# Optimization experiments

Hardware: AMD Instinct MI355X
Metric: run time of the kernel (lower is better)

## Reference

```python
"""Hybrid streaming-encoder residual block (1 layer), parallel head groups.

Per layer:
  h   = RMSNorm_pre(x)
  p   = h @ w_in            one combined input projection, columns partitioned into
                            [sb_q | sb_k | sb_v | sb_gate | mla_c_q | mla_c_kv | mla_k_rope | mla_gate]
  o_A = stick-breaking attention (8 heads x 128, no positional encoding, strictly causal)
  o_B = multi-head latent attention (8 heads, low-rank q / kv latents, decoupled rotary key,
        block-causal chunk mask with CHUNK = 64)
  y   = concat(o_A * silu(sb_gate), o_B * silu(mla_gate)) @ w_out
  x   = x + RMSNorm_post(y)

Inputs:  x (BATCH, SEQ, D_MODEL) float32, positions (BATCH, SEQ) int32, per-layer weights
         stacked along a leading DEPTH axis.
Output:  (BATCH, SEQ, D_MODEL)
"""
import math
import jax, jax.numpy as jnp
from jax import lax
import numpy as np

D_MODEL = 2048
BATCH = 1
SEQ = 8192
DEPTH = 1

CHUNK = 64
Q_BLOCK = 128
EPS = 1e-6
SB_HEADS = 8
SB_HEAD_DIM = 128
SB_WIDTH = SB_HEADS * SB_HEAD_DIM
MLA_HEADS = 8
MLA_NOPE_DIM = 128
MLA_ROPE_DIM = 64
MLA_QK_DIM = MLA_NOPE_DIM + MLA_ROPE_DIM
MLA_V_DIM = 128
MLA_WIDTH = MLA_HEADS * MLA_V_DIM
Q_LORA_RANK = 512
KV_LORA_RANK = 256
ROPE_THETA = 10000.0
D_MIX = SB_WIDTH + MLA_WIDTH
IN_SPLITS = (SB_WIDTH, SB_WIDTH, SB_WIDTH, SB_WIDTH,
             Q_LORA_RANK, KV_LORA_RANK, MLA_ROPE_DIM, MLA_WIDTH)
D_IN = sum(IN_SPLITS)


def rms_norm(x, w):
    xf = x.astype(jnp.float32)
    y = xf * lax.rsqrt(jnp.mean(xf * xf, axis=-1, keepdims=True) + EPS)
    return (y * w.astype(jnp.float32)).astype(x.dtype)


def rope_tables(positions):
    inv_freq = ROPE_THETA ** (-jnp.arange(0, MLA_ROPE_DIM, 2, dtype=jnp.float32) / MLA_ROPE_DIM)
    ang = positions.astype(jnp.float32)[..., None] * inv_freq
    return jnp.cos(ang), jnp.sin(ang)


def apply_rope(x, cos, sin):
    x1, x2 = jnp.split(x.astype(jnp.float32), 2, axis=-1)
    out = jnp.concatenate([x1 * cos - x2 * sin, x2 * cos + x1 * sin], axis=-1)
    return out.astype(x.dtype)


def to_heads(t, n_heads):
    b, s, _ = t.shape
    return t.reshape(b, s, n_heads, -1).transpose(0, 2, 1, 3)


def from_heads(t):
    b, h, s, d = t.shape
    return t.transpose(0, 2, 1, 3).reshape(b, s, h * d)


def stick_breaking_attention(q, k, v):
    '''q, k, v: (B, H, S, D). A[t,s] = beta[t,s] * prod_{s<j<t} (1 - beta[t,j]), s < t.'''
    seq, d = q.shape[2], q.shape[3]
    scale = 1.0 / math.sqrt(d)
    outs = []
    for b0 in range(0, seq, Q_BLOCK):
        kl = b0 + Q_BLOCK
        z = jnp.einsum('bhqd,bhkd->bhqk', q[:, :, b0:kl], k[:, :, :kl]).astype(jnp.float32) * scale
        t_idx = b0 + jnp.arange(Q_BLOCK)[:, None]
        s_idx = jnp.arange(kl)[None, :]
        before = s_idx < t_idx
        log_keep = jnp.where(before, jax.nn.log_sigmoid(-z), 0.0)
        later = lax.cumsum(log_keep, axis=3, reverse=True) - log_keep
        a = jnp.where(before, jnp.exp(jax.nn.log_sigmoid(z) + later), 0.0)
        outs.append(jnp.einsum('bhqk,bhkd->bhqd', a.astype(v.dtype), v[:, :, :kl]))
    return jnp.concatenate(outs, axis=2)


def chunk_causal_softmax_attention(q, k, v):
    '''q, k: (B, H, S, Dqk); v: (B, H, S, Dv). Frame t reads frames of chunks <= chunk(t).'''
    seq, d = q.shape[2], q.shape[3]
    scale = 1.0 / math.sqrt(d)
    outs = []
    for b0 in range(0, seq, Q_BLOCK):
        kl = b0 + Q_BLOCK
        s_ = jnp.einsum('bhqd,bhkd->bhqk', q[:, :, b0:kl], k[:, :, :kl]).astype(jnp.float32) * scale
        t_chunk = (b0 + jnp.arange(Q_BLOCK))[:, None] // CHUNK
        s_chunk = jnp.arange(kl)[None, :] // CHUNK
        s_ = jnp.where(s_chunk <= t_chunk, s_, -jnp.inf)
        p = jax.nn.softmax(s_, axis=-1)
        outs.append(jnp.einsum('bhqk,bhkd->bhqd', p.astype(v.dtype), v[:, :, :kl]))
    return jnp.concatenate(outs, axis=2)


def hybrid_layer(x, cos, sin, pre_norm_w, w_in, q_norm_w, w_q_up, kv_norm_w, w_kv_up, w_out, post_norm_w):
    b, s, _ = x.shape
    h = rms_norm(x, pre_norm_w)
    proj = h @ w_in
    split_pts = tuple(int(i) for i in np.cumsum(IN_SPLITS)[:-1])
    sb_q, sb_k, sb_v, sb_gate, c_q, c_kv, k_rope, mla_gate = jnp.split(proj, split_pts, axis=-1)

    o_a = from_heads(stick_breaking_attention(to_heads(sb_q, SB_HEADS),
                                              to_heads(sb_k, SB_HEADS),
                                              to_heads(sb_v, SB_HEADS)))

    q_full = (rms_norm(c_q, q_norm_w) @ w_q_up).reshape(b, s, MLA_HEADS, MLA_QK_DIM)
    q_nope, q_rot = jnp.split(q_full, [MLA_NOPE_DIM], axis=-1)
    q_rot = apply_rope(q_rot, cos[:, :, None, :], sin[:, :, None, :])
    kv = (rms_norm(c_kv, kv_norm_w) @ w_kv_up).reshape(b, s, MLA_HEADS, MLA_NOPE_DIM + MLA_V_DIM)
    k_nope, v_mla = jnp.split(kv, [MLA_NOPE_DIM], axis=-1)
    k_rot = apply_rope(k_rope, cos, sin)
    k_rot = jnp.broadcast_to(k_rot[:, :, None, :], (b, s, MLA_HEADS, MLA_ROPE_DIM))
    q_mla = jnp.concatenate([q_nope, q_rot], axis=-1).transpose(0, 2, 1, 3)
    k_mla = jnp.concatenate([k_nope, k_rot], axis=-1).transpose(0, 2, 1, 3)
    o_b = from_heads(chunk_causal_softmax_attention(q_mla, k_mla, v_mla.transpose(0, 2, 1, 3)))

    mixed = jnp.concatenate([o_a * jax.nn.silu(sb_gate), o_b * jax.nn.silu(mla_gate)], axis=-1)
    y = mixed @ w_out
    return x + rms_norm(y, post_norm_w)


def setup_inputs(seed: int = 0) -> dict:
    key = jax.random.key(seed)
    ks = jax.random.split(key, 12)
    f32 = jnp.float32
    x = jax.random.normal(ks[0], (BATCH, SEQ, D_MODEL), f32)
    positions = jnp.broadcast_to(jnp.arange(SEQ, dtype=jnp.int32)[None, :], (BATCH, SEQ))
    pre_norm_w = 1.0 + 0.05 * jax.random.normal(ks[1], (DEPTH, D_MODEL), f32)
    w_in = jax.random.normal(ks[2], (DEPTH, D_MODEL, D_IN), f32) * D_MODEL ** -0.5
    q_norm_w = 1.0 + 0.05 * jax.random.normal(ks[3], (DEPTH, Q_LORA_RANK), f32)
    w_q_up = jax.random.normal(ks[4], (DEPTH, Q_LORA_RANK, MLA_HEADS * MLA_QK_DIM), f32) * Q_LORA_RANK ** -0.5
    kv_norm_w = 1.0 + 0.05 * jax.random.normal(ks[5], (DEPTH, KV_LORA_RANK), f32)
    w_kv_up = jax.random.normal(ks[6], (DEPTH, KV_LORA_RANK, MLA_HEADS * (MLA_NOPE_DIM + MLA_V_DIM)), f32) * KV_LORA_RANK ** -0.5
    w_out = jax.random.normal(ks[7], (DEPTH, D_MIX, D_MODEL), f32) * D_MIX ** -0.5
    post_norm_w = 1.0 + 0.05 * jax.random.normal(ks[8], (DEPTH, D_MODEL), f32)
    return {'x': x, 'positions': positions, 'pre_norm_w': pre_norm_w, 'w_in': w_in,
            'q_norm_w': q_norm_w, 'w_q_up': w_q_up, 'kv_norm_w': kv_norm_w, 'w_kv_up': w_kv_up,
            'w_out': w_out, 'post_norm_w': post_norm_w}


def reference(x, positions, pre_norm_w, w_in, q_norm_w, w_q_up, kv_norm_w, w_kv_up, w_out, post_norm_w):
    cos, sin = rope_tables(positions)
    for i in range(DEPTH):
        x = hybrid_layer(x, cos, sin, pre_norm_w[i], w_in[i], q_norm_w[i], w_q_up[i],
                         kv_norm_w[i], w_kv_up[i], w_out[i], post_norm_w[i])
    return x
```

## Files before the change

### kernel.hip

```cpp
#include <hip/hip_runtime.h>
#include <hip/hip_cooperative_groups.h>
#include <cstdio>
namespace cg = cooperative_groups;

#define DI __device__ __forceinline__
typedef unsigned short u16;
using bf16x8 = __attribute__((ext_vector_type(8))) short;
using f32x16 = __attribute__((ext_vector_type(16))) float;
using f32x4  = __attribute__((ext_vector_type(4))) float;
using f32x2  = __attribute__((ext_vector_type(2))) float;
using u32x4  = __attribute__((ext_vector_type(4))) unsigned;
using u32x2  = __attribute__((ext_vector_type(2))) unsigned;
typedef __bf16 bf16x2_t __attribute__((ext_vector_type(2)));

constexpr int S = 8192, DM = 2048, DIN = 5952, DINP = 6016;
constexpr float EPS = 1e-6f;

constexpr size_t OFF_XB    = 0;
constexpr size_t OFF_WINT  = OFF_XB   + (size_t)S * DM * 2;
constexpr size_t OFF_WQT   = OFF_WINT + (size_t)DINP * DM * 2;
constexpr size_t OFF_WKVT  = OFF_WQT  + (size_t)1536 * 512 * 2;
constexpr size_t OFF_WOT   = OFF_WKVT + (size_t)2048 * 256 * 2;
constexpr size_t OFF_RSTDX = OFF_WOT  + (size_t)2048 * 2048 * 2;
constexpr size_t OFF_COS   = OFF_RSTDX + (size_t)S * 4;
constexpr size_t OFF_SIN   = OFF_COS  + (size_t)S * 32 * 4;
constexpr size_t OFF_SBQ   = OFF_SIN  + (size_t)S * 32 * 4;
constexpr size_t OFF_SBK   = OFF_SBQ  + (size_t)S * 1024 * 2;
constexpr size_t OFF_SBVT  = OFF_SBK  + (size_t)S * 1024 * 2;
constexpr size_t OFF_GATE  = OFF_SBVT + (size_t)S * 1024 * 2;
constexpr size_t OFF_CQ    = OFF_GATE + (size_t)S * 2048 * 2;
constexpr size_t OFF_CKV   = OFF_CQ   + (size_t)S * 512 * 2;
constexpr size_t OFF_KROT  = OFF_CKV  + (size_t)S * 256 * 2;
constexpr size_t OFF_CQSS  = OFF_KROT + (size_t)S * 64 * 2;
constexpr size_t OFF_CKVSS = OFF_CQSS + (size_t)S * 8 * 4;
constexpr size_t OFF_QMLA  = OFF_CKVSS + (size_t)S * 4 * 4;
constexpr size_t OFF_KNOPE = OFF_QMLA + (size_t)S * 1536 * 2;
constexpr size_t OFF_MVT   = OFF_KNOPE + (size_t)S * 1024 * 2;
constexpr size_t OFF_YSS   = OFF_MVT  + (size_t)S * 1024 * 2;
constexpr size_t OFF_CTR   = OFF_YSS  + (size_t)S * 32 * 4;
constexpr size_t OFF_BAR   = OFF_CTR + 2048;
constexpr size_t WS_END    = OFF_BAR + 16384;
constexpr size_t OFF_MIXED = OFF_XB;
constexpr size_t OFF_PART  = OFF_WINT;
constexpr size_t PART_STRIDE = 65536 + 2048;
static_assert(256 * PART_STRIDE <= (size_t)DINP * DM * 2, "partials must fit in the dead w_in^T region");
constexpr size_t OFF_FLAG  = OFF_CTR + 64;
constexpr size_t OFF_Y     = OFF_SBQ;

constexpr int LDS_BYTES = 73728 + 256;
constexpr int LDS_BARST = 73728;

struct Params {
  const float* x; const int* pos; const float* pre_w; const float* w_in; const float* qn_w; const float* w_qup;
  const float* kvn_w; const float* w_kvup; const float* w_out; const float* post_w; float* out; unsigned char* ws;
};

DI unsigned pack2(float lo, float hi) { f32x2 v = {lo, hi}; bf16x2_t r = __builtin_convertvector(v, bf16x2_t); return __builtin_bit_cast(unsigned, r); }
DI float bflo(unsigned w) { return __uint_as_float(w << 16); }
DI float bfhi(unsigned w) { return __uint_as_float(w & 0xffff0000u); }
DI void store4bf(u16* dst, float a, float b, float c, float d) { u32x2 v = {pack2(a, b), pack2(c, d)}; *(u32x2*)dst = v; }
DI float xhalf_sum(float v) { auto rr = __builtin_amdgcn_permlane32_swap(__float_as_uint(v), __float_as_uint(v), false, false); return __uint_as_float(rr[0]) + __uint_as_float(rr[1]); }
DI float xhalf_max(float v) { auto rr = __builtin_amdgcn_permlane32_swap(__float_as_uint(v), __float_as_uint(v), false, false); return fmaxf(__uint_as_float(rr[0]), __uint_as_float(rr[1])); }
DI float xhalf_other(float v, int h) { auto rr = __builtin_amdgcn_permlane32_swap(__float_as_uint(v), __float_as_uint(v), false, false); return __uint_as_float(h ? rr[0] : rr[1]); }
DI float wave_sum(float v, int lane) {
#pragma unroll
  for (int o = 32; o > 0; o >>= 1) v += __int_as_float(__builtin_amdgcn_ds_bpermute((lane ^ o) << 2, __float_as_int(v)));
  return v;
}
DI int fresh_tid() { int t = threadIdx.x; asm volatile("" : "+v"(t)); return t; }
DI float silu(float v) { return v * __builtin_amdgcn_rcpf(1.f + __builtin_amdgcn_exp2f(-1.4426950408889634f * v)); }
DI void dma16(const void* gsrc, char* lds_wave_base) { __builtin_amdgcn_global_load_lds((const unsigned*)gsrc, (unsigned*)lds_wave_base, 16, 0, 0); }

template <int OFF> DI void ds_rd128(bf16x8& dst, unsigned addr) { asm volatile("ds_read_b128 %0, %1 offset:%2" : "=v"(dst) : "v"(addr), "i"(OFF)); }
template <int OFF> DI void ds_rd64(u32x2& dst, unsigned addr)  { asm volatile("ds_read_b64 %0, %1 offset:%2" : "=v"(dst) : "v"(addr), "i"(OFF)); }
template <int N> DI void lgkm_wait1(bf16x8& a) { asm volatile("s_waitcnt lgkmcnt(%1)" : "+v"(a) : "i"(N)); }
template <int N> DI void lgkm_wait2(bf16x8& a, bf16x8& b) { asm volatile("s_waitcnt lgkmcnt(%2)" : "+v"(a), "+v"(b) : "i"(N)); }
template <int N> DI void lgkm_wait2(u32x2& a, u32x2& b)   { asm volatile("s_waitcnt lgkmcnt(%2)" : "+v"(a), "+v"(b) : "i"(N)); }

DI u32x4 widen16(u32x2 a, u32x2 b) {
  auto r0 = __builtin_amdgcn_permlane32_swap(a[0], b[0], false, false);
  auto r1 = __builtin_amdgcn_permlane32_swap(a[1], b[1], false, false);
  u32x4 w = {r0[0], r1[0], r0[1], r1[1]};
  return w;
}

DI float vmax3(float a, float b, float c) { float r; asm("v_max3_f32 %0, %1, %2, %3" : "=v"(r) : "v"(a), "v"(b), "v"(c)); return r; }
DI float vmax3_first(float a, float b, float c) { float r; asm("s_nop 11\n\tv_max3_f32 %0, %1, %2, %3" : "=v"(r) : "v"(a), "v"(b), "v"(c)); return r; }
#define MFMA(a, b, c) __builtin_amdgcn_mfma_f32_32x32x16_bf16((a), (b), (c), 0, 0, 0)

constexpr int GM = 256, GN = 128, G_STAGE_B = 24576;
DI size_t kblk(int rows, int row, int k) { return ((size_t)(k >> 5) * rows + row) * 32 + (k & 31); }
template <bool SWAP>
DI void gemm_mainloop(f32x16 (&acc)[4][2], const u16* __restrict__ A, int lda, const u16* __restrict__ Bt, int ldb, int K, int m0, int n0, char* lds) {
  const int tid = fresh_tid(), wid = __builtin_amdgcn_readfirstlane(tid >> 6), lane = tid & 63, r32 = lane & 31, h = lane >> 5, wr = wid >> 1, wc = wid & 1;
#pragma unroll
  for (int a = 0; a < 4; ++a)
#pragma unroll
    for (int b = 0; b < 2; ++b)
#pragma unroll
      for (int r = 0; r < 16; ++r) acc[a][b][r] = 0.f;
  const int srow = wid * 16 + (lane >> 2);
  const int schunk = (lane & 3) ^ ((lane >> 4) & 3);
  const char* Ab = (const char*)(A + (size_t)m0 * 32);
  const char* Bb = (const char*)(Bt + (size_t)n0 * 32);
  const unsigned aoff = (unsigned)((srow * 32 + schunk * 8) * 2), boff = aoff;
  const size_t astage = (size_t)lda * 64, bstage = (size_t)ldb * 64;
  char* wbase = lds + wid * 1024 + lane * 16;
  u32x4 ra[4], rb[2];
#define G_LOAD(s_) do { const char* a_ = Ab + (size_t)(s_) * astage + aoff; const char* b_ = Bb + (size_t)(s_) * bstage + boff; \
    _Pragma("unroll") for (int i = 0; i < 4; ++i) ra[i] = *(const u32x4*)(a_ + i * 4096); \
    _Pragma("unroll") for (int i = 0; i < 2; ++i) rb[i] = *(const u32x4*)(b_ + i * 4096); } while (0)
#define G_WRITE(bufoff) do { \
    _Pragma("unroll") for (int i = 0; i < 4; ++i) *(u32x4*)(wbase + (bufoff) + i * 4096) = ra[i]; \
    _Pragma("unroll") for (int i = 0; i < 2; ++i) *(u32x4*)(wbase + (bufoff) + 16384 + i * 4096) = rb[i]; } while (0)
  const int nk = K >> 5;
  __syncthreads();
  G_LOAD(0); G_WRITE(0); G_LOAD(1);
  __syncthreads();
  const int swz = (r32 >> 2) & 3;
  const int arow = (wr * 128 + r32) * 64, brow = 16384 + (wc * 64 + r32) * 64;
  bf16x8 af[2][4], bfr[2][2];
#define F_READ(set, St_) do { const int co_ = ((2 * (set) + h) ^ swz) << 4; \
    _Pragma("unroll") for (int t = 0; t < 4; ++t) af[set][t] = *(const bf16x8*)((St_) + arow + t * 2048 + co_); \
    _Pragma("unroll") for (int t = 0; t < 2; ++t) bfr[set][t] = *(const bf16x8*)((St_) + brow + t * 2048 + co_); } while (0)
#define F_MMA(set) do { _Pragma("unroll") for (int mt = 0; mt < 4; ++mt) _Pragma("unroll") for (int nt = 0; nt < 2; ++nt) \
    acc[mt][nt] = SWAP ? MFMA(af[set][mt], bfr[set][nt], acc[mt][nt]) : MFMA(bfr[set][nt], af[set][mt], acc[mt][nt]); } while (0)
#pragma unroll 1
  for (int s_ = 0; s_ < nk; ++s_) {
    const int cur = (s_ & 1) * G_STAGE_B, nxt = G_STAGE_B - cur;
    const char* St = lds + cur;
    F_READ(0, St);
    __builtin_amdgcn_sched_barrier(0);
    if (s_ > 0) F_MMA(1);
    __builtin_amdgcn_sched_barrier(0);
    F_READ(1, St);
    if (s_ + 1 < nk) G_WRITE(nxt);
    if (s_ + 2 < nk) G_LOAD(s_ + 2);
    __builtin_amdgcn_sched_barrier(0);
    F_MMA(0);
    __builtin_amdgcn_sched_barrier(0);
    __syncthreads();
  }
  F_MMA(1);
#undef F_READ
#undef F_MMA
#undef G_LOAD
#undef G_WRITE
}

template <bool SILU, bool KB = false>
DI void store_strip(const f32x16 (&acc)[4][2], u16* base, int ld, int col0, int tok0, const float (&rs)[4], int r32, int h) {
#pragma unroll
  for (int mt = 0; mt < 4; ++mt) {
    u16* rowp = KB ? base + kblk(S, tok0 + mt * 32 + r32, col0) + 8 * h : base + (size_t)(tok0 + mt * 32 + r32) * ld + col0 + 8 * h;
    const size_t ntstep = KB ? (size_t)S * 32 : 32;
#pragma unroll
    for (int nt = 0; nt < 2; ++nt)
#pragma unroll
      for (int k = 0; k < 2; ++k) {
        u32x2 pk[2];
#pragma unroll
        for (int e = 0; e < 2; ++e) {
          const int g = 2 * k + e;
          float v0 = acc[mt][nt][4 * g] * rs[mt], v1 = acc[mt][nt][4 * g + 1] * rs[mt], v2 = acc[mt][nt][4 * g + 2] * rs[mt], v3 = acc[mt][nt][4 * g + 3] * rs[mt];
          if (SILU) { v0 = silu(v0); v1 = silu(v1); v2 = silu(v2); v3 = silu(v3); }
          pk[e][0] = pack2(v0, v1); pk[e][1] = pack2(v2, v3);
        }
        *(u32x4*)(rowp + nt * ntstep + 16 * k) = widen16(pk[0], pk[1]);
      }
    __builtin_amdgcn_sched_barrier(0);
  }
}
template <bool SILU>
DI void store_strip_rows(const f32x16 (&acc)[4][2], u16* base, int ld, int col0, int tok0, const float (&rs)[4], int r32, int h, char* lds, int wid, int lane) {
  char* wl = lds + wid * 16384;
#pragma unroll
  for (int mt = 0; mt < 4; ++mt) {
    const int row = mt * 32 + r32;
#pragma unroll
    for (int nt = 0; nt < 2; ++nt)
#pragma unroll
      for (int k = 0; k < 2; ++k) {
        u32x2 pk[2];
#pragma unroll
        for (int e = 0; e < 2; ++e) {
          const int g = 2 * k + e;
          float v0 = acc[mt][nt][4 * g] * rs[mt], v1 = acc[mt][nt][4 * g + 1] * rs[mt], v2 = acc[mt][nt][4 * g + 2] * rs[mt], v3 = acc[mt][nt][4 * g + 3] * rs[mt];
          if (SILU) { v0 = silu(v0); v1 = silu(v1); v2 = silu(v2); v3 = silu(v3); }
          pk[e][0] = pack2(v0, v1); pk[e][1] = pack2(v2, v3);
        }
        const int c = nt * 4 + 2 * k + h;
        *(u32x4*)(wl + row * 128 + ((c ^ (row & 7)) << 4)) = widen16(pk[0], pk[1]);
      }
    __builtin_amdgcn_sched_barrier(0);
  }
  const int rr = lane >> 3, c = lane & 7;
  u16* gp = base + (size_t)(tok0 + rr) * ld + col0 + c * 8;
#pragma unroll
  for (int i = 0; i < 16; ++i) {
    const int row = i * 8 + rr;
    const u32x4 v = *(const u32x4*)(wl + row * 128 + ((c ^ (row & 7)) << 4));
    *(u32x4*)(gp + (size_t)(i * 8) * ld) = v;
  }
}
DI void store_rope_strip(const f32x16 (&acc)[4][2], u16* base, int ld, int col0, int tok0, const float (&rs)[4], int r32, int h, const float* COS, const float* SIN) {
#pragma unroll
  for (int mt = 0; mt < 4; ++mt) {
    const int tok = tok0 + mt * 32 + r32;
    u16* rowp = base + (size_t)tok * ld + col0 + 4 * h;
#pragma unroll
    for (int g = 0; g < 4; ++g) {
      const f32x4 c = *(const f32x4*)(COS + (size_t)tok * 32 + 8 * g + 4 * h);
      const f32x4 s = *(const f32x4*)(SIN + (size_t)tok * 32 + 8 * g + 4 * h);
      float o1[4], o2[4];
#pragma unroll
      for (int i = 0; i < 4; ++i) {
        const float x1 = acc[mt][0][4 * g + i] * rs[mt], x2 = acc[mt][1][4 * g + i] * rs[mt];
        o1[i] = x1 * c[i] - x2 * s[i]; o2[i] = x2 * c[i] + x1 * s[i];
      }
      store4bf(rowp + 8 * g, o1[0], o1[1], o1[2], o1[3]);
      store4bf(rowp + 32 + 8 * g, o2[0], o2[1], o2[2], o2[3]);
      __builtin_amdgcn_sched_barrier(0);
    }
  }
}
DI void strip_sumsq(const f32x16 (&acc)[4][2], float* ss, int nslot, int slot, int tok0, const float (&rs)[4], int r32, int h) {
#pragma unroll
  for (int mt = 0; mt < 4; ++mt) {
    float s = 0.f;
#pragma unroll
    for (int nt = 0; nt < 2; ++nt)
#pragma unroll
      for (int r = 0; r < 16; ++r) { const float v = acc[mt][nt][r] * rs[mt]; s += v * v; }
    s = xhalf_sum(s);
    if (h == 0) ss[(size_t)(tok0 + mt * 32 + r32) * nslot + slot] = s;
  }
}
template <bool KVSS>
DI void store_strip_T(const f32x16 (&acc)[4][2], u16* baseT, int feat0, int tok0, const float* rsrc, int r32, int h) {
#pragma unroll
  for (int mt = 0; mt < 4; ++mt)
#pragma unroll
    for (int k = 0; k < 2; ++k) {
      f32x4 r4[2];
#pragma unroll
      for (int e = 0; e < 2; ++e) {
        const int tb = tok0 + mt * 32 + 8 * (2 * k + e) + 4 * h;
        if (KVSS) {
#pragma unroll
          for (int i = 0; i < 4; ++i) { const f32x4 a = *(const f32x4*)(rsrc + (size_t)(tb + i) * 4); r4[e][i] = rsqrtf(((a[0] + a[1]) + (a[2] + a[3])) * (1.f / 256.f) + EPS); }
        } else r4[e] = *(const f32x4*)(rsrc + tb);
      }
#pragma unroll
      for (int nt = 0; nt < 2; ++nt) {
        u32x2 pk[2];
#pragma unroll
        for (int e = 0; e < 2; ++e) {
          const int g = 2 * k + e;
          pk[e][0] = pack2(acc[mt][nt][4 * g] * r4[e][0], acc[mt][nt][4 * g + 1] * r4[e][1]);
          pk[e][1] = pack2(acc[mt][nt][4 * g + 2] * r4[e][2], acc[mt][nt][4 * g + 3] * r4[e][3]);
        }
        const u32x4 w_ = {pk[0][0], pk[0][1], pk[1][0], pk[1][1]};
        *(u32x4*)(baseT + (size_t)(feat0 + nt * 32 + r32) * S + tok0 + mt * 32 + 16 * k + 8 * h) = w_;
      }
    }
}

DI void p1_tile(const Params& p, int tm, int tn, char* lds) {
  unsigned char* ws = p.ws;
  const int wid = __builtin_amdgcn_readfirstlane(fresh_tid() >> 6), wr = wid >> 1, wc = wid & 1;
  const int m0 = tm * GM, n0 = tn * GN;
  const u16* A = (const u16*)(ws + OFF_XB); const u16* Bt = (const u16*)(ws + OFF_WINT);
  const float* rstdx = (const float*)(ws + OFF_RSTDX);
  const int tok0 = m0 + wr * 128;
  f32x16 acc[4][2];
  if (n0 >= 2048 && n0 < 3072) {
    gemm_mainloop<true>(acc, A, S, Bt, DINP, DM, m0, n0, lds);
    const int lane = fresh_tid() & 63, r32 = lane & 31, h = lane >> 5;
    store_strip_T<false>(acc, (u16*)(ws + OFF_SBVT), n0 - 2048 + wc * 64, tok0, rstdx, r32, h);
    return;
  }
  gemm_mainloop<false>(acc, A, S, Bt, DINP, DM, m0, n0, lds);
  const int lane = fresh_tid() & 63, r32 = lane & 31, h = lane >> 5;
  float rs[4];
#pragma unroll
  for (int mt = 0; mt < 4; ++mt) rs[mt] = rstdx[tok0 + mt * 32 + r32];
  const int fb = n0 + wc * 64;
  if (fb < 1024)      store_strip_rows<false>(acc, (u16*)(ws + OFF_SBQ), 1024, fb, tok0, rs, r32, h, lds, wid, lane);
  else if (fb < 2048) store_strip_rows<false>(acc, (u16*)(ws + OFF_SBK), 1024, fb - 1024, tok0, rs, r32, h, lds, wid, lane);
  else if (fb < 4096) store_strip_rows<true>(acc, (u16*)(ws + OFF_GATE), 2048, fb - 3072, tok0, rs, r32, h, lds, wid, lane);
  else if (fb < 4608) { store_strip<false, true>(acc, (u16*)(ws + OFF_CQ), 512, fb - 4096, tok0, rs, r32, h); strip_sumsq(acc, (float*)(ws + OFF_CQSS), 8, (fb - 4096) >> 6, tok0, rs, r32, h); }
  else if (fb < 4864) { store_strip<false, true>(acc, (u16*)(ws + OFF_CKV), 256, fb - 4608, tok0, rs, r32, h); strip_sumsq(acc, (float*)(ws + OFF_CKVSS), 4, (fb - 4608) >> 6, tok0, rs, r32, h); }
  else if (fb < 4928) store_rope_strip(acc, (u16*)(ws + OFF_KROT), 64, 0, tok0, rs, r32, h, (const float*)(ws + OFF_COS), (const float*)(ws + OFF_SIN));
  else if (fb < DIN)  store_strip_rows<true>(acc, (u16*)(ws + OFF_GATE), 2048, 1024 + fb - 4928, tok0, rs, r32, h, lds, wid, lane);
}

DI void p2_q_tile(const Params& p, int tm, int tn, char* lds) {
  unsigned char* ws = p.ws;
  const int wid = __builtin_amdgcn_readfirstlane(fresh_tid() >> 6), wr = wid >> 1, wc = wid & 1;
  const int m0 = tm * GM, n0 = tn * GN, tok0 = m0 + wr * 128;
// ... 29 lines not shown
#pragma unroll
    for (int mt = 0; mt < 4; ++mt) rs[mt] = kv_rstd(sskv, tok0 + mt * 32 + r32);
    store_strip_rows<false>(acc, (u16*)(ws + OFF_KNOPE), 1024, hd * 128 + wc * 64, tok0, rs, r32, h, lds, wid, lane);
  }
}

DI void p4_tile(const Params& p, int tm, int tn, char* lds) {
  unsigned char* ws = p.ws;
  const int wid = __builtin_amdgcn_readfirstlane(fresh_tid() >> 6), wr = wid >> 1, wc = wid & 1;
  const int m0 = tm * GM, n0 = tn * GN, tok0 = m0 + wr * 128;
  f32x16 acc[4][2];
  gemm_mainloop<false>(acc, (const u16*)(ws + OFF_MIXED), S, (const u16*)(ws + OFF_WOT), 2048, 2048, m0, n0, lds);
  const int lane = fresh_tid() & 63, r32 = lane & 31, h = lane >> 5;
  const int fb = n0 + wc * 64;
  const float one[4] = {1.f, 1.f, 1.f, 1.f};
  store_strip_rows<false>(acc, (u16*)(ws + OFF_Y), 2048, fb, tok0, one, r32, h, lds, wid, lane);
  strip_sumsq(acc, (float*)(ws + OFF_YSS), 32, fb >> 6, tok0, one, r32, h);
}

constexpr int SB_VT = 24576, LDS_MISC = 40960;
constexpr int MLA_KN = 0, MLA_KR = 32768, MLA_VT = 49152;

DI void vt_load(u32x4 (&vreg)[4], const u16* VT, int head, int key0, int tid) {
  const char* base = (const char*)(VT + (size_t)(head * 128) * S + key0);
  const unsigned voff = (unsigned)(((tid >> 3) * S + (tid & 7) * 8) * 2);
#pragma unroll
  for (int i = 0; i < 4; ++i) vreg[i] = *(const u32x4*)(base + (size_t)(32 * i) * S * 2 + voff);
}
template <int LDS_VT>
DI void vt_write(const u32x4 (&vreg)[4], char* lds, int tid) {
  const int d = tid >> 3, c = tid & 7, sw = (d >> 1) & 7;
  char* b0 = lds + LDS_VT + d * 128 + ((c ^ sw) << 4);
#pragma unroll
  for (int i = 0; i < 4; ++i) *(u32x4*)(b0 + i * 4096) = vreg[i];
}
template <int LDS_VT>
DI void pv_tile(f32x16 (&o)[4], const bf16x8 (&pf)[2][2], const char* lds, int r32, int h) {
  const int sw = (r32 >> 1) & 7;
  const unsigned base = (unsigned)(size_t)(lds + LDS_VT + r32 * 128);
  unsigned adr[4];
#pragma unroll
  for (int k = 0; k < 4; ++k) adr[k] = base + (((2 * k + h) ^ sw) << 4);
  bf16x8 vf[4];
#define PV_READ(q) do { switch ((q) >> 2) { \
    case 0: ds_rd128<0>(vf[(q) & 3], adr[(q) & 3]); break; \
    case 1: ds_rd128<4096>(vf[(q) & 3], adr[(q) & 3]); break; \
    case 2: ds_rd128<8192>(vf[(q) & 3], adr[(q) & 3]); break; \
    default: ds_rd128<12288>(vf[(q) & 3], adr[(q) & 3]); break; } } while (0)
  PV_READ(0); PV_READ(1); PV_READ(2);
#pragma unroll
  for (int q = 0; q < 16; ++q) {
    if (q + 3 < 16) PV_READ(q + 3);
    if (q + 3 < 16) lgkm_wait1<3>(vf[q & 3]); else if (q + 2 < 16) lgkm_wait1<2>(vf[q & 3]); else if (q + 1 < 16) lgkm_wait1<1>(vf[q & 3]); else lgkm_wait1<0>(vf[q & 3]);
    o[q >> 2] = MFMA(vf[q & 3], pf[(q >> 1) & 1][q & 1], o[q >> 2]);
  }
#undef PV_READ
}
DI bf16x8 pack8(const f32x16& x, int s2) {
  const u32x4 w = {pack2(x[8 * s2], x[8 * s2 + 1]), pack2(x[8 * s2 + 2], x[8 * s2 + 3]), pack2(x[8 * s2 + 4], x[8 * s2 + 5]), pack2(x[8 * s2 + 6], x[8 * s2 + 7])};
  return __builtin_bit_cast(bf16x8, w);
}
DI void attn_store(const f32x16 (&o)[4], float scale, const u16* gate, u16* mixed, int tok, int col0, int h) {
  const u16* gp = gate + (size_t)tok * 2048 + col0 + 4 * h;
  u16* op = mixed + kblk(S, tok, col0) + 8 * h;
#pragma unroll
  for (int dt = 0; dt < 4; ++dt)
#pragma unroll
    for (int k = 0; k < 2; ++k) {
      u32x2 pk[2];
#pragma unroll
      for (int e = 0; e < 2; ++e) {
        const int g = 2 * k + e;
        const u32x2 gw = *(const u32x2*)(gp + dt * 32 + 8 * g);
        pk[e][0] = pack2(o[dt][4 * g] * scale * bflo(gw[0]), o[dt][4 * g + 1] * scale * bfhi(gw[0]));
        pk[e][1] = pack2(o[dt][4 * g + 2] * scale * bflo(gw[1]), o[dt][4 * g + 3] * scale * bfhi(gw[1]));
      }
      *(u32x4*)(op + (size_t)dt * S * 32 + 16 * k) = widen16(pk[0], pk[1]);
    }
}

DI void mla_item(const Params& p, int head, int qb, int t0, int t1, int mode, int pr, char* lds) {
  unsigned char* ws = p.ws;
  const int tid = fresh_tid(), wid = __builtin_amdgcn_readfirstlane(tid >> 6), lane = tid & 63, r32 = lane & 31, h = lane >> 5;
  const u16* Q = (const u16*)(ws + OFF_QMLA); const u16* KN = (const u16*)(ws + OFF_KNOPE); const u16* KR = (const u16*)(ws + OFF_KROT); const u16* VT = (const u16*)(ws + OFF_MVT);
  const int tok = qb * 128 + wid * 32 + r32;
  bf16x8 qf[12];
#pragma unroll
  for (int ks = 0; ks < 12; ++ks) qf[ks] = *(const bf16x8*)(Q + (size_t)tok * 1536 + head * 192 + ks * 16 + h * 8);
  f32x16 o[4];
#pragma unroll
  for (int dt = 0; dt < 4; ++dt)
#pragma unroll
    for (int r = 0; r < 16; ++r) o[dt][r] = 0.f;
  float m = -1e30f, l = 0.f;
  const int mynt = 2 * qb + 1 + (wid >> 1);
  constexpr float C = 0.07216878364870323f * 1.4426950408889634f;
  constexpr float MLA_THR = 8.f * 1.4426950408889634f;
  u32x4 vreg[4];
  const int knr = wid * 4 + (lane >> 4), krr = wid * 8 + (lane >> 3);
  const unsigned kn_off = (unsigned)((knr * 1024 + (((lane & 15) ^ (knr & 15)) * 8)) * 2);
  const unsigned kr_off = (unsigned)((krr * 64 + (((lane & 7) ^ ((krr >> 1) & 7)) * 8)) * 2);
  const unsigned v_off = (unsigned)(((tid >> 3) * S + (tid & 7) * 8) * 2);
#define STAGE_PIECE(i, tn) do { \
    if ((i) < 4) dma16((const char*)(KN + (size_t)(tn) * 64 * 1024 + head * 128) + kn_off + (i) * 32768, lds + MLA_KN + ((tn) & 1) * 16384 + wid * 1024 + (i) * 4096); \
    else if ((i) < 6) dma16((const char*)(KR + (size_t)(tn) * 64 * 64) + kr_off + ((i) - 4) * 4096, lds + MLA_KR + ((tn) & 1) * 8192 + wid * 1024 + ((i) - 4) * 4096); \
    else vreg[(i) - 6] = *(const u32x4*)((const char*)(VT + (size_t)(head * 128) * S + (size_t)(tn) * 64) + (size_t)(32 * ((i) - 6)) * S * 2 + v_off); } while (0)
  __syncthreads();
#pragma unroll
  for (int i = 0; i < 10; ++i) STAGE_PIECE(i, t0);
  const int sw16 = r32 & 15, sw8 = (r32 >> 1) & 7;
  const int swv = (r32 >> 1) & 7;
  const unsigned vbase = (unsigned)(size_t)(lds + MLA_VT + r32 * 128);
  unsigned adrv[4];
#pragma unroll
  for (int k = 0; k < 4; ++k) adrv[k] = vbase + (((2 * k + h) ^ swv) << 4);
  for (int t = t0; t < t1; ++t) {
    __syncthreads();
    vt_write<MLA_VT>(vreg, lds, tid);
    asm volatile("s_waitcnt vmcnt(0)" ::: "memory");
    __syncthreads();
    const bool more = t + 1 < t1;
    if (t < mynt) {
      const unsigned knu = (unsigned)(size_t)(lds + MLA_KN + (t & 1) * 16384 + r32 * 256);
      const unsigned kru = (unsigned)(size_t)(lds + MLA_KR + (t & 1) * 8192 + r32 * 128);
      f32x16 sa, sb;
#pragma unroll
      for (int r = 0; r < 16; ++r) { sa[r] = 0.f; sb[r] = 0.f; }
      bf16x8 kf[3];
      bf16x8 vf[4];
      bf16x8 pfa[2], pfb[2];
      float mx1 = 0.f, alpha = 1.f, negm = 0.f, ps = 0.f;
#define K_READ(j) do { const int ks_ = (j) % 12; \
        if (ks_ < 8) { const unsigned a_ = knu + (((2 * ks_ + h) ^ sw16) << 4); if ((j) >= 12) ds_rd128<8192>(kf[(j) % 3], a_); else ds_rd128<0>(kf[(j) % 3], a_); } \
        else { const unsigned a_ = kru + (((2 * (ks_ - 8) + h) ^ sw8) << 4); if ((j) >= 12) ds_rd128<4096>(kf[(j) % 3], a_); else ds_rd128<0>(kf[(j) % 3], a_); } } while (0)
#define V_READ(n) do { const int k_ = ((n) >> 3) * 2 + ((n) & 1); switch (((n) >> 1) & 3) { \
        case 0: ds_rd128<0>(vf[(n) & 3], adrv[k_]); break; \
        case 1: ds_rd128<4096>(vf[(n) & 3], adrv[k_]); break; \
        case 2: ds_rd128<8192>(vf[(n) & 3], adrv[k_]); break; \
        default: ds_rd128<12288>(vf[(n) & 3], adrv[k_]); break; } } while (0)
      K_READ(0); K_READ(1);
#pragma unroll
      for (int ks = 0; ks < 12; ++ks) {
        K_READ(ks + 2);
        lgkm_wait1<2>(kf[ks % 3]);
        sa = MFMA(kf[ks % 3], qf[ks], sa);
        if (more && ks < 10) STAGE_PIECE(ks, t + 1);
        __builtin_amdgcn_sched_barrier(0);
      }
#pragma unroll
      for (int ks = 0; ks < 12; ++ks) {
        if (ks < 10) K_READ(12 + ks + 2); else if (ks == 10) V_READ(0); else { V_READ(1); V_READ(2); }
        if (ks < 10) lgkm_wait1<2>(kf[ks % 3]); else if (ks == 10) lgkm_wait1<2>(kf[ks % 3]); else lgkm_wait1<3>(kf[ks % 3]);
        sb = MFMA(kf[ks % 3], qf[ks], sb);
        if (ks == 0) { mx1 = vmax3(vmax3(vmax3_first(sa[0], sa[1], sa[2]), sa[3], sa[4]), sa[5], sa[6]); }
        else if (ks == 1) { mx1 = vmax3(vmax3(vmax3(vmax3(mx1, sa[7], sa[8]), sa[9], sa[10]), sa[11], sa[12]), sa[13], sa[14]); mx1 = fmaxf(mx1, sa[15]); }
        else if (ks == 2) { const float mx = xhalf_max(mx1) * C;     if (__all(mx - m <= MLA_THR)) { alpha = 1.f; } else { const float mnew = fmaxf(m, mx); alpha = __builtin_amdgcn_exp2f(m - mnew); m = mnew; } negm = -m; }
        else if (ks == 3) { if (!__all(alpha == 1.f)) {
#pragma unroll
            for (int dt = 0; dt < 4; ++dt)
#pragma unroll
              for (int r = 0; r < 16; ++r) o[dt][r] *= alpha; } }
        else if (ks < 8) {
#pragma unroll
          for (int i = 0; i < 4; ++i) sa[4 * (ks - 4) + i] = __builtin_amdgcn_exp2f(fmaf(sa[4 * (ks - 4) + i], C, negm)); }
        else if (ks == 8) { ps = ((sa[0] + sa[1]) + (sa[2] + sa[3])) + ((sa[4] + sa[5]) + (sa[6] + sa[7])) + (((sa[8] + sa[9]) + (sa[10] + sa[11])) + ((sa[12] + sa[13]) + (sa[14] + sa[15]))); }
        else if (ks == 9) { l = l * alpha + ps; }
        else if (ks == 10) pfa[0] = pack8(sa, 0);
        else pfa[1] = pack8(sa, 1);
        __builtin_amdgcn_sched_barrier(0);
      }
#pragma unroll
      for (int q = 0; q < 8; ++q) {
        V_READ(q + 3);
        lgkm_wait1<3>(vf[q & 3]);
        o[q >> 1] = MFMA(vf[q & 3], pfa[q & 1], o[q >> 1]);
        if (q == 0) { mx1 = vmax3(vmax3(vmax3_first(sb[0], sb[1], sb[2]), sb[3], sb[4]), sb[5], sb[6]); }
        else if (q == 1) { mx1 = vmax3(vmax3(vmax3(vmax3(mx1, sb[7], sb[8]), sb[9], sb[10]), sb[11], sb[12]), sb[13], sb[14]); mx1 = fmaxf(mx1, sb[15]);
                           const float mx = xhalf_max(mx1) * C;     if (__all(mx - m <= MLA_THR)) { alpha = 1.f; } else { const float mnew = fmaxf(m, mx); alpha = __builtin_amdgcn_exp2f(m - mnew); m = mnew; } negm = -m; }
        else if (q < 6) {
#pragma unroll
          for (int i = 0; i < 4; ++i) sb[4 * (q - 2) + i] = __builtin_amdgcn_exp2f(fmaf(sb[4 * (q - 2) + i], C, negm)); }
        else if (q == 6) { ps = ((sb[0] + sb[1]) + (sb[2] + sb[3])) + ((sb[4] + sb[5]) + (sb[6] + sb[7])) + (((sb[8] + sb[9]) + (sb[10] + sb[11])) + ((sb[12] + sb[13]) + (sb[14] + sb[15]))); l = l * alpha + ps; }
        else { pfb[0] = pack8(sb, 0); pfb[1] = pack8(sb, 1); }
        __builtin_amdgcn_sched_barrier(0);
      }
      if (!__all(alpha == 1.f)) {
#pragma unroll
        for (int dt = 0; dt < 4; ++dt)
#pragma unroll
          for (int r = 0; r < 16; ++r) o[dt][r] *= alpha;
      }
      __builtin_amdgcn_sched_barrier(0);
#pragma unroll
      for (int q = 8; q < 16; ++q) {
        if (q + 3 < 16) V_READ(q + 3);
        if (q + 3 < 16) lgkm_wait1<3>(vf[q & 3]); else if (q + 2 < 16) lgkm_wait1<2>(vf[q & 3]); else if (q + 1 < 16) lgkm_wait1<1>(vf[q & 3]); else lgkm_wait1<0>(vf[q & 3]);
          o[(q >> 1) & 3] = MFMA(vf[q & 3], pfb[q & 1], o[(q >> 1) & 3]);
        __builtin_amdgcn_sched_barrier(0);
      }
#undef K_READ
#undef V_READ
    } else if (more) {
#pragma unroll
      for (int i = 0; i < 10; ++i) STAGE_PIECE(i, t + 1);
    }
  }
#undef STAGE_PIECE
  int tok2 = tok; asm volatile("" : "+v"(tok2));
  float* part = (float*)(ws + OFF_PART + (size_t)pr * PART_STRIDE);
  unsigned* flag = (unsigned*)(ws + OFF_FLAG) + pr;
  if (mode == 1) {
#pragma unroll
    for (int dt = 0; dt < 4; ++dt)
#pragma unroll
      for (int r = 0; r < 16; ++r) part[(dt * 16 + r) * 256 + tid] = o[dt][r];
    part[16384 + tid] = m; part[16384 + 256 + tid] = l;
    asm volatile("s_waitcnt vmcnt(0)" ::: "memory");
    __syncthreads();
    if (tid == 0) {
      __builtin_amdgcn_fence(__ATOMIC_RELEASE, "agent");
      asm volatile("s_waitcnt vmcnt(0)" ::: "memory");
      __hip_atomic_store(flag, 1u, __ATOMIC_RELAXED, __HIP_MEMORY_SCOPE_AGENT);
    }
    return;
  }
  if (mode == 2) {
    if (tid == 0) {
      unsigned sp = 0;
      while (__hip_atomic_load(flag, __ATOMIC_RELAXED, __HIP_MEMORY_SCOPE_AGENT) == 0u) { __builtin_amdgcn_s_sleep(2); if (++sp > (1u << 22)) break; }
      __builtin_amdgcn_fence(__ATOMIC_ACQUIRE, "agent");
      asm volatile("s_waitcnt vmcnt(0)" ::: "memory");
    }
    __syncthreads();
    const float mb = part[16384 + tid], lb = part[16384 + 256 + tid];
    const float mm = fmaxf(m, mb), fa = __builtin_amdgcn_exp2f(m - mm), fb = __builtin_amdgcn_exp2f(mb - mm);
    l = l * fa + lb * fb;
#pragma unroll
    for (int dt = 0; dt < 4; ++dt)
#pragma unroll
      for (int r = 0; r < 16; ++r) o[dt][r] = o[dt][r] * fa + part[(dt * 16 + r) * 256 + tid] * fb;
  }
  l = xhalf_sum(l);
  attn_store(o, 1.f / l, (const u16*)(ws + OFF_GATE), (u16*)(ws + OFF_MIXED), tok2, 1024 + head * 128, h);
}

constexpr float SB_DONE = -120.f;
DI void sb_block32(f32x16& s, float& c, int key0, int tok, int h) {
  constexpr float SC = 0.08838834764831845f;
  float lk[16];
#pragma unroll
  for (int r = 0; r < 16; ++r) {
    const int key = key0 + (r & 3) + 8 * (r >> 2) + 4 * h;
    const float z = s[r] * SC;
    const float sp = fmaxf(z, 0.f) + __logf(1.f + __expf(-fabsf(z)));
    const bool valid = key < tok;
    lk[r] = valid ? -sp : 0.f;
    s[r] = valid ? (z - sp) : -1e30f;
  }
  float G[4], PG[4], T[4];
#pragma unroll
  for (int g = 0; g < 4; ++g) { G[g] = (lk[4 * g] + lk[4 * g + 1]) + (lk[4 * g + 2] + lk[4 * g + 3]); PG[g] = xhalf_other(G[g], h); T[g] = G[g] + PG[g]; }
  float ST[4]; ST[3] = 0.f; ST[2] = T[3]; ST[1] = T[3] + T[2]; ST[0] = ST[1] + T[1];
  const float total = ST[0] + T[0];
#pragma unroll
  for (int g = 0; g < 4; ++g) {
    const float base = c + ST[g] + (h == 0 ? PG[g] : 0.f);
    const float l3 = base, l2 = l3 + lk[4 * g + 3], l1 = l2 + lk[4 * g + 2], l0 = l1 + lk[4 * g + 1];
    s[4 * g + 3] = __expf(s[4 * g + 3] + l3); s[4 * g + 2] = __expf(s[4 * g + 2] + l2);
    s[4 * g + 1] = __expf(s[4 * g + 1] + l1); s[4 * g]     = __expf(s[4 * g] + l0);
  }
  c += total;
}
DI void sb_item(const Params& p, int head, int qb, char* lds) {
  unsigned char* ws = p.ws;
  const int tid = fresh_tid(), wid = __builtin_amdgcn_readfirstlane(tid >> 6), lane = tid & 63, r32 = lane & 31, h = lane >> 5;
  const u16* Q = (const u16*)(ws + OFF_SBQ); const u16* Kg = (const u16*)(ws + OFF_SBK); const u16* VT = (const u16*)(ws + OFF_SBVT);
  const int tok = qb * 128 + wid * 32 + r32, tokmax = qb * 128 + wid * 32 + 31;
  unsigned qoff = (unsigned)((tok * 1024 + head * 128 + h * 8) * 2);
  f32x16 o[4];
#pragma unroll
  for (int dt = 0; dt < 4; ++dt)
#pragma unroll
    for (int r = 0; r < 16; ++r) o[dt][r] = 0.f;
  float c = 0.f; int wdone = 0;
  u32x4 kreg[4], vreg[4];
  const int srow = tid >> 3, sc = tid & 7;
  const unsigned k_off = (unsigned)((srow * 1024 + sc * 8) * 2);
  char* kw = lds + srow * 256 + ((sc ^ (srow & 15)) << 4);
#define K_LOAD(t) do { const char* a_ = (const char*)(Kg + (size_t)(t) * 64 * 1024 + head * 128); kreg[0] = *(const u32x4*)(a_ + k_off); kreg[1] = *(const u32x4*)(a_ + 128 + k_off); \
    kreg[2] = *(const u32x4*)(a_ + 32 * 2048 + k_off); kreg[3] = *(const u32x4*)(a_ + 32 * 2048 + 128 + k_off); } while (0)
#define K_WRITE() do { char* kw2_ = (char*)((size_t)kw ^ 128); *(u32x4*)(kw) = kreg[0]; *(u32x4*)(kw2_) = kreg[1]; \
    *(u32x4*)(kw + 32 * 256) = kreg[2]; *(u32x4*)(kw2_ + 32 * 256) = kreg[3]; } while (0)
  const int T0 = 2 * qb + 1;
  K_LOAD(T0); vt_load(vreg, VT, head, T0 * 64, tid);
  volatile int* flags = (volatile int*)(lds + LDS_MISC + 16);
  const char* kb0 = lds + r32 * 256;
  const int sw = r32 & 15;
  for (int t = T0; t >= 0; --t) {
    if (lane == 0) flags[wid] = wdone;
    __syncthreads();
    if (flags[0] & flags[1] & flags[2] & flags[3]) break;
    K_WRITE(); vt_write<SB_VT>(vreg, lds, tid);
    __syncthreads();
    bf16x8 pf[2][2];
    const bool act = (t * 64 < tokmax) && !wdone;
    if (act) {
      bf16x8 qf[8];
      asm volatile("" : "+v"(qoff));
#pragma unroll
      for (int ks = 0; ks < 8; ++ks) qf[ks] = *(const bf16x8*)((const char*)Q + qoff + ks * 32);
      {
        f32x16 s1;
#pragma unroll
        for (int r = 0; r < 16; ++r) s1[r] = 0.f;
#pragma unroll
        for (int ks = 0; ks < 8; ++ks) s1 = MFMA(*(const bf16x8*)(kb0 + 32 * 256 + (((2 * ks + h) ^ sw) << 4)), qf[ks], s1);
        sb_block32(s1, c, t * 64 + 32, tok, h);
        pf[1][0] = pack8(s1, 0); pf[1][1] = pack8(s1, 1);
      }
      __builtin_amdgcn_sched_barrier(0);
      {
        f32x16 s0;
#pragma unroll
        for (int r = 0; r < 16; ++r) s0[r] = 0.f;
#pragma unroll
        for (int ks = 0; ks < 8; ++ks) s0 = MFMA(*(const bf16x8*)(kb0 + (((2 * ks + h) ^ sw) << 4)), qf[ks], s0);
        sb_block32(s0, c, t * 64, tok, h);
        pf[0][0] = pack8(s0, 0); pf[0][1] = pack8(s0, 1);
      }
    }
// ... 246 lines not shown
```

Measured before the change: 670.8 us.

## Use direct global-to-LDS DMA in GEMM mainloop and plain fmax in MLA softmax

The GEMM mainloop no longer stages tiles through registers with a global load followed by an LDS store. It issues global_load_lds DMA into the next buffer at the start of each iteration and waits on vmcnt before the barrier, which frees VGPRs and removes the LDS write instructions. The lookahead drops from two stages to one, so less global latency is hidden. Separately, the inline-asm v_max3 chains, including the s_nop-padded one, are replaced by fmaxf trees so the compiler can schedule the reductions itself.

```diff
diff --git a/kernel.hip b/kernel.hip
--- a/kernel.hip
+++ b/kernel.hip
@@ -83,9 +83,6 @@
   u32x4 w = {r0[0], r1[0], r0[1], r1[1]};
   return w;
 }
-
-DI float vmax3(float a, float b, float c) { float r; asm("v_max3_f32 %0, %1, %2, %3" : "=v"(r) : "v"(a), "v"(b), "v"(c)); return r; }
-DI float vmax3_first(float a, float b, float c) { float r; asm("s_nop 11\n\tv_max3_f32 %0, %1, %2, %3" : "=v"(r) : "v"(a), "v"(b), "v"(c)); return r; }
 #define MFMA(a, b, c) __builtin_amdgcn_mfma_f32_32x32x16_bf16((a), (b), (c), 0, 0, 0)
 
 constexpr int GM = 256, GN = 128, G_STAGE_B = 24576;
@@ -105,17 +102,14 @@
   const char* Bb = (const char*)(Bt + (size_t)n0 * 32);
   const unsigned aoff = (unsigned)((srow * 32 + schunk * 8) * 2), boff = aoff;
   const size_t astage = (size_t)lda * 64, bstage = (size_t)ldb * 64;
-  char* wbase = lds + wid * 1024 + lane * 16;
-  u32x4 ra[4], rb[2];
-#define G_LOAD(s_) do { const char* a_ = Ab + (size_t)(s_) * astage + aoff; const char* b_ = Bb + (size_t)(s_) * bstage + boff; \
-    _Pragma("unroll") for (int i = 0; i < 4; ++i) ra[i] = *(const u32x4*)(a_ + i * 4096); \
-    _Pragma("unroll") for (int i = 0; i < 2; ++i) rb[i] = *(const u32x4*)(b_ + i * 4096); } while (0)
-#define G_WRITE(bufoff) do { \
-    _Pragma("unroll") for (int i = 0; i < 4; ++i) *(u32x4*)(wbase + (bufoff) + i * 4096) = ra[i]; \
-    _Pragma("unroll") for (int i = 0; i < 2; ++i) *(u32x4*)(wbase + (bufoff) + 16384 + i * 4096) = rb[i]; } while (0)
+  char* dbase = lds + wid * 1024;
+#define G_DMA(bufoff, s_) do { const char* a_ = Ab + (size_t)(s_) * astage + aoff; const char* b_ = Bb + (size_t)(s_) * bstage + boff; \
+    _Pragma("unroll") for (int i = 0; i < 4; ++i) dma16(a_ + i * 4096, dbase + (bufoff) + i * 4096); \
+    _Pragma("unroll") for (int i = 0; i < 2; ++i) dma16(b_ + i * 4096, dbase + (bufoff) + 16384 + i * 4096); } while (0)
   const int nk = K >> 5;
   __syncthreads();
-  G_LOAD(0); G_WRITE(0); G_LOAD(1);
+  G_DMA(0, 0);
+  asm volatile("s_waitcnt vmcnt(0)" ::: "memory");
   __syncthreads();
   const int swz = (r32 >> 2) & 3;
   const int arow = (wr * 128 + r32) * 64, brow = 16384 + (wc * 64 + r32) * 64;
@@ -129,23 +123,23 @@
   for (int s_ = 0; s_ < nk; ++s_) {
     const int cur = (s_ & 1) * G_STAGE_B, nxt = G_STAGE_B - cur;
     const char* St = lds + cur;
+    if (s_ + 1 < nk) G_DMA(nxt, s_ + 1);
+    __builtin_amdgcn_sched_barrier(0);
     F_READ(0, St);
     __builtin_amdgcn_sched_barrier(0);
     if (s_ > 0) F_MMA(1);
     __builtin_amdgcn_sched_barrier(0);
     F_READ(1, St);
-    if (s_ + 1 < nk) G_WRITE(nxt);
-    if (s_ + 2 < nk) G_LOAD(s_ + 2);
     __builtin_amdgcn_sched_barrier(0);
     F_MMA(0);
     __builtin_amdgcn_sched_barrier(0);
+    asm volatile("s_waitcnt vmcnt(0)" ::: "memory");
     __syncthreads();
   }
   F_MMA(1);
 #undef F_READ
 #undef F_MMA
-#undef G_LOAD
-#undef G_WRITE
+#undef G_DMA
 }
 
 template <bool SILU, bool KB = false>
@@ -481,8 +475,8 @@
         if (ks < 10) K_READ(12 + ks + 2); else if (ks == 10) V_READ(0); else { V_READ(1); V_READ(2); }
         if (ks < 10) lgkm_wait1<2>(kf[ks % 3]); else if (ks == 10) lgkm_wait1<2>(kf[ks % 3]); else lgkm_wait1<3>(kf[ks % 3]);
         sb = MFMA(kf[ks % 3], qf[ks], sb);
-        if (ks == 0) { mx1 = vmax3(vmax3(vmax3_first(sa[0], sa[1], sa[2]), sa[3], sa[4]), sa[5], sa[6]); }
-        else if (ks == 1) { mx1 = vmax3(vmax3(vmax3(vmax3(mx1, sa[7], sa[8]), sa[9], sa[10]), sa[11], sa[12]), sa[13], sa[14]); mx1 = fmaxf(mx1, sa[15]); }
+        if (ks == 0) { mx1 = fmaxf(fmaxf(fmaxf(sa[0], sa[1]), fmaxf(sa[2], sa[3])), fmaxf(fmaxf(sa[4], sa[5]), fmaxf(sa[6], sa[7]))); }
+        else if (ks == 1) { mx1 = fmaxf(mx1, fmaxf(fmaxf(fmaxf(sa[8], sa[9]), fmaxf(sa[10], sa[11])), fmaxf(fmaxf(sa[12], sa[13]), fmaxf(sa[14], sa[15])))); }
         else if (ks == 2) { const float mx = xhalf_max(mx1) * C;     if (__all(mx - m <= MLA_THR)) { alpha = 1.f; } else { const float mnew = fmaxf(m, mx); alpha = __builtin_amdgcn_exp2f(m - mnew); m = mnew; } negm = -m; }
         else if (ks == 3) { if (!__all(alpha == 1.f)) {
 #pragma unroll
@@ -503,8 +497,8 @@
         V_READ(q + 3);
         lgkm_wait1<3>(vf[q & 3]);
         o[q >> 1] = MFMA(vf[q & 3], pfa[q & 1], o[q >> 1]);
-        if (q == 0) { mx1 = vmax3(vmax3(vmax3_first(sb[0], sb[1], sb[2]), sb[3], sb[4]), sb[5], sb[6]); }
-        else if (q == 1) { mx1 = vmax3(vmax3(vmax3(vmax3(mx1, sb[7], sb[8]), sb[9], sb[10]), sb[11], sb[12]), sb[13], sb[14]); mx1 = fmaxf(mx1, sb[15]);
+        if (q == 0) { mx1 = fmaxf(fmaxf(fmaxf(sb[0], sb[1]), fmaxf(sb[2], sb[3])), fmaxf(fmaxf(sb[4], sb[5]), fmaxf(sb[6], sb[7]))); }
+        else if (q == 1) { mx1 = fmaxf(mx1, fmaxf(fmaxf(fmaxf(sb[8], sb[9]), fmaxf(sb[10], sb[11])), fmaxf(fmaxf(sb[12], sb[13]), fmaxf(sb[14], sb[15]))));
                            const float mx = xhalf_max(mx1) * C;     if (__all(mx - m <= MLA_THR)) { alpha = 1.f; } else { const float mnew = fmaxf(m, mx); alpha = __builtin_amdgcn_exp2f(m - mnew); m = mnew; } negm = -m; }
         else if (q < 6) {
 #pragma unroll
```

New measurement: 656.4 us. 1.02x faster.
